# Kernel tuning notes

Measured on AMD Instinct MI355X. Metric: run time of the kernel, lower is better.

Reference implementation:

```python
"""Two layers of a hybrid bidirectional encoder trunk, applied with shared weights to two request groups.

Layer l uses token mixer (l mod 2): 0 = sliding-window grouped-query attention (|i-j| <= 128) with a learned
per-head sink logit and partial rotary; 1 = bidirectional multi-scale retention (RetNet) in chunkwise-recurrent form.
Each layer is a macaron: x += 0.5*post(FFN1(pre(x))); x += post(mixer(pre(x))); x += 0.5*post(FFN2(pre(x))),
with sandwich RMSNorms around every sub-layer.
Inputs : x_prompt (BATCH, SEQ, D_MODEL), x_sample (DEC_BATCH, DEC_SEQ, D_MODEL), weights.
Outputs: (y_prompt (BATCH, SEQ, D_MODEL), y_sample (DEC_BATCH, DEC_SEQ, D_MODEL)).
"""
import jax, jax.numpy as jnp
from jax import lax
import numpy as np


D_MODEL = 1024
BATCH = 8
SEQ = 2048
DEPTH = 2
DEC_BATCH = 4
DEC_SEQ = 4096

N_MIXERS = 2
N_ATTN_LAYERS = (DEPTH + 1) // 2
N_RET_LAYERS = DEPTH // 2
HEAD_DIM = 64
N_HEADS = D_MODEL // HEAD_DIM
N_KV_HEADS = 4
GROUP = N_HEADS // N_KV_HEADS
WINDOW = 128
BLOCK = 128
ROT_DIM = HEAD_DIM // 4
ROPE_THETA = 500000.0
Q_DIM = N_HEADS * HEAD_DIM
KV_DIM = N_KV_HEADS * HEAD_DIM
QKV_DIM = Q_DIM + 2 * KV_DIM
RET_HEADS = 4
RET_QK_DIM = D_MODEL // RET_HEADS
RET_V_TOTAL = 2 * D_MODEL
RET_V_DIM = RET_V_TOTAL // RET_HEADS
RET_IN_DIM = 2 * D_MODEL + 2 * RET_V_TOTAL
RET_THETA = 10000.0
CHUNK = 128
D_FF = 2816
FFN_RESIDUAL = 0.5
NORM_EPS = 1e-6


def rmsnorm(x, g):
    x32 = x.astype(jnp.float32)
    y = x32 * lax.rsqrt(jnp.mean(x32 * x32, axis=-1, keepdims=True) + NORM_EPS)
    return (y * g.astype(jnp.float32)).astype(x.dtype)


def rotary(x, n_rot, theta):
    L = x.shape[1]
    half = n_rot // 2
    inv_freq = theta ** (-jnp.arange(half, dtype=jnp.float32) / half)
    ang = jnp.arange(L, dtype=jnp.float32)[:, None] * inv_freq[None, :]
    cos = jnp.cos(ang)[None, :, None, :]
    sin = jnp.sin(ang)[None, :, None, :]
    xr = x[..., :n_rot].astype(jnp.float32)
    x1, x2 = xr[..., :half], xr[..., half:]
    rot = jnp.concatenate([x1 * cos - x2 * sin, x2 * cos + x1 * sin], axis=-1)
    return jnp.concatenate([rot.astype(x.dtype), x[..., n_rot:]], axis=-1)


def swiglu(h, w_in, w_out):
    gate, up = jnp.split(h @ w_in, 2, axis=-1)
    return (jax.nn.silu(gate) * up) @ w_out


def windowed_gqa(h, w_qkv, w_o, sink):
    B, L, _ = h.shape
    nb = L // BLOCK
    qkv = h @ w_qkv
    q = qkv[..., :Q_DIM].reshape(B, L, N_HEADS, HEAD_DIM)
    k = qkv[..., Q_DIM:Q_DIM + KV_DIM].reshape(B, L, N_KV_HEADS, HEAD_DIM)
    v = qkv[..., Q_DIM + KV_DIM:].reshape(B, L, N_KV_HEADS, HEAD_DIM)
    q = rotary(q, ROT_DIM, ROPE_THETA)
    k = rotary(k, ROT_DIM, ROPE_THETA)
    qb = q.reshape(B, nb, BLOCK, N_KV_HEADS, GROUP, HEAD_DIM)
    pad = ((0, 0), (BLOCK, BLOCK), (0, 0), (0, 0))
    kp = jnp.pad(k, pad).reshape(B, nb + 2, BLOCK, N_KV_HEADS, HEAD_DIM)
    vp = jnp.pad(v, pad).reshape(B, nb + 2, BLOCK, N_KV_HEADS, HEAD_DIM)
    kb = jnp.concatenate([kp[:, :-2], kp[:, 1:-1], kp[:, 2:]], axis=2)
    vb = jnp.concatenate([vp[:, :-2], vp[:, 1:-1], vp[:, 2:]], axis=2)
    s = jnp.einsum('bnqgrd,bnkgd->bngrqk', qb, kb).astype(jnp.float32) * (HEAD_DIM ** -0.5)
    qi = jnp.arange(BLOCK)
    kj = jnp.arange(3 * BLOCK)
    rel = kj[None, :] - BLOCK - qi[:, None]
    kpos = jnp.arange(nb)[:, None] * BLOCK + kj[None, :] - BLOCK
    valid = (jnp.abs(rel) <= WINDOW)[None] & ((kpos >= 0) & (kpos < L))[:, None, :]
    s = jnp.where(valid[None, :, None, None], s, -jnp.inf)
    sink_l = sink.astype(jnp.float32).reshape(N_KV_HEADS, GROUP)[None, None, :, :, None, None]
    m = jnp.maximum(jnp.max(s, axis=-1, keepdims=True), sink_l)
    p = jnp.exp(s - m)
    denom = jnp.sum(p, axis=-1, keepdims=True) + jnp.exp(sink_l - m)
    p = (p / denom).astype(vb.dtype)
    o = jnp.einsum('bngrqk,bnkgd->bnqgrd', p, vb).reshape(B, L, Q_DIM)
    return o @ w_o


def retention_direction(q, k, v, log_gamma, strict):
    B, L, H, dk = q.shape
    dv = v.shape[-1]
    nc = L // CHUNK
    i = jnp.arange(CHUNK, dtype=jnp.float32)
    diff = i[:, None] - i[None, :]
    mask = (diff > 0) if strict else (diff >= 0)
    decay = jnp.where(mask[None], jnp.exp(log_gamma[:, None, None] * jnp.maximum(diff, 0.0)[None]), 0.0)
    qc = q.reshape(B, nc, CHUNK, H, dk)
    kc = k.reshape(B, nc, CHUNK, H, dk)
    vc = v.reshape(B, nc, CHUNK, H, dv)
    s = jnp.einsum('bnihd,bnjhd->bnhij', qc, kc) * decay
    intra = jnp.einsum('bnhij,bnjhe->bnihe', s, vc)
    q_decay = jnp.exp(log_gamma[None, :] * (i[:, None] + 1.0))
    k_decay = jnp.exp(log_gamma[None, :] * (CHUNK - 1.0 - i)[:, None])
    chunk_decay = jnp.exp(log_gamma * CHUNK)

    def step(state, xs):
        qn, kn, vn = xs
        cross = jnp.einsum('bihd,bhde->bihe', qn, state) * q_decay[None, :, :, None]
        state = chunk_decay[None, :, None, None] * state + jnp.einsum(
            'bjhd,bjhe->bhde', kn * k_decay[None, :, :, None], vn)
        return state, cross

    state0 = jnp.zeros((B, H, dk, dv), jnp.float32)
    _, cross = lax.scan(step, state0, (jnp.moveaxis(qc, 1, 0), jnp.moveaxis(kc, 1, 0), jnp.moveaxis(vc, 1, 0)))
    out = intra + jnp.moveaxis(cross, 0, 1)
    return out.reshape(B, L, H, dv)


def retention(h, w_in, w_o, decay_fwd, decay_bwd):
    B, L, _ = h.shape
    proj = h @ w_in
    q = proj[..., :D_MODEL].reshape(B, L, RET_HEADS, RET_QK_DIM)
    k = proj[..., D_MODEL:2 * D_MODEL].reshape(B, L, RET_HEADS, RET_QK_DIM)
    v = proj[..., 2 * D_MODEL:2 * D_MODEL + RET_V_TOTAL].reshape(B, L, RET_HEADS, RET_V_DIM)
    g = proj[..., 2 * D_MODEL + RET_V_TOTAL:]
    q = rotary(q, RET_QK_DIM, RET_THETA).astype(jnp.float32)
    k = rotary(k, RET_QK_DIM, RET_THETA).astype(jnp.float32) * (RET_QK_DIM ** -0.5)
    v = v.astype(jnp.float32)
    lg_f = jax.nn.log_sigmoid(decay_fwd.astype(jnp.float32))
    lg_b = jax.nn.log_sigmoid(decay_bwd.astype(jnp.float32))
    y_f = retention_direction(q, k, v, lg_f, False)
    y_b = jnp.flip(retention_direction(jnp.flip(q, 1), jnp.flip(k, 1), jnp.flip(v, 1), lg_b, True), 1)
    y = y_f + y_b
    y = y * lax.rsqrt(jnp.mean(y * y, axis=-1, keepdims=True) + NORM_EPS)
    y = y.reshape(B, L, RET_V_TOTAL).astype(h.dtype)
    return (jax.nn.silu(g) * y) @ w_o


def trunk(x, norm_gains, ffn_w_in, ffn_w_out, attn_w_qkv, attn_w_o, attn_sink,
          ret_w_in, ret_w_o, ret_decay_fwd, ret_decay_bwd):
    for l in range(DEPTH):
        g = norm_gains[l]
        x = x + FFN_RESIDUAL * rmsnorm(swiglu(rmsnorm(x, g[0]), ffn_w_in[l, 0], ffn_w_out[l, 0]), g[1])
        h = rmsnorm(x, g[2])
        if l % N_MIXERS == 0:
            a = l // N_MIXERS
            mix = windowed_gqa(h, attn_w_qkv[a], attn_w_o[a], attn_sink[a])
        else:
            r = l // N_MIXERS
            mix = retention(h, ret_w_in[r], ret_w_o[r], ret_decay_fwd[r], ret_decay_bwd[r])
        x = x + rmsnorm(mix, g[3])
        x = x + FFN_RESIDUAL * rmsnorm(swiglu(rmsnorm(x, g[4]), ffn_w_in[l, 1], ffn_w_out[l, 1]), g[5])
    return x


def setup_inputs(seed: int = 0) -> dict:
    key = jax.random.key(seed)
    ks = jax.random.split(key, 14)
    f32 = jnp.float32
    base = 1.0 - 2.0 ** (-5.0 - np.arange(RET_HEADS))
    decay_logit = jnp.asarray(np.log(base / (1.0 - base)).astype(np.float32))[None, :]
    return {
        'x_prompt': jax.random.normal(ks[0], (BATCH, SEQ, D_MODEL), f32),
        'x_sample': jax.random.normal(ks[1], (DEC_BATCH, DEC_SEQ, D_MODEL), f32),
        'norm_gains': 1.0 + 0.05 * jax.random.normal(ks[2], (DEPTH, 6, D_MODEL), f32),
        'ffn_w_in': jax.random.normal(ks[3], (DEPTH, 2, D_MODEL, 2 * D_FF), f32) * D_MODEL ** -0.5,
        'ffn_w_out': jax.random.normal(ks[4], (DEPTH, 2, D_FF, D_MODEL), f32) * D_FF ** -0.5,
        'attn_w_qkv': jax.random.normal(ks[5], (N_ATTN_LAYERS, D_MODEL, QKV_DIM), f32) * D_MODEL ** -0.5,
        'attn_w_o': jax.random.normal(ks[6], (N_ATTN_LAYERS, Q_DIM, D_MODEL), f32) * Q_DIM ** -0.5,
        'attn_sink': 0.5 * jax.random.normal(ks[7], (N_ATTN_LAYERS, N_HEADS), f32),
        'ret_w_in': jax.random.normal(ks[8], (N_RET_LAYERS, D_MODEL, RET_IN_DIM), f32) * D_MODEL ** -0.5,
        'ret_w_o': jax.random.normal(ks[9], (N_RET_LAYERS, RET_V_TOTAL, D_MODEL), f32) * RET_V_TOTAL ** -0.5,
        'ret_decay_fwd': decay_logit + 0.01 * jax.random.normal(ks[10], (N_RET_LAYERS, RET_HEADS), f32),
        'ret_decay_bwd': decay_logit + 0.01 * jax.random.normal(ks[11], (N_RET_LAYERS, RET_HEADS), f32),
    }


def reference(x_prompt, x_sample, norm_gains, ffn_w_in, ffn_w_out, attn_w_qkv, attn_w_o, attn_sink,
              ret_w_in, ret_w_o, ret_decay_fwd, ret_decay_bwd):
    y_prompt = trunk(x_prompt, norm_gains, ffn_w_in, ffn_w_out, attn_w_qkv, attn_w_o, attn_sink,
                     ret_w_in, ret_w_o, ret_decay_fwd, ret_decay_bwd)
    y_sample = trunk(x_sample, norm_gains, ffn_w_in, ffn_w_out, attn_w_qkv, attn_w_o, attn_sink,
                     ret_w_in, ret_w_o, ret_decay_fwd, ret_decay_bwd)
    return (y_prompt, y_sample)
```

## Files before the change

kernel.hip:

```cpp
#include <hip/hip_runtime.h>
#include <hip/hip_cooperative_groups.h>
#include <cstdio>
namespace cg = cooperative_groups;

#ifndef DUPMASK
#define DUPMASK 0
#endif
#ifndef PROBE_P
#define PROBE_P 23
#endif
#ifndef ONE_LAUNCH
#define ONE_LAUNCH 1
#endif

#define LAS __attribute__((address_space(3)))
#define DI __device__ __forceinline__
typedef unsigned short bf16_t;
typedef short bf16x8 __attribute__((ext_vector_type(8)));
typedef short s16x4 __attribute__((ext_vector_type(4)));
typedef float f32x4 __attribute__((ext_vector_type(4)));
typedef float f32x16 __attribute__((ext_vector_type(16)));
typedef unsigned u32x4 __attribute__((ext_vector_type(4)));
typedef unsigned u32x2 __attribute__((ext_vector_type(2)));

// ... 380 lines not shown
  }
}
DI void transpose8(float (&v)[8], int lane) { tstage8<4>(v, lane); tstage8<2>(v, lane); tstage8<1>(v, lane); }
struct PhRetIn {
  unsigned char* ws; const char* H; int rb; int K;
  DI bool next(int i, Unit& u) const { int L = i * (int)gridDim.x + (int)blockIdx.x; if (L >= 1024) return false;
    const char* W = (const char*)(ws + OFF_MIX_IN);
    if (L < 512) { tile_remap(L, 64, 8, u.pm, u.pn); u.seg = 0; u.a = H + (size_t)(rb + u.pm * 256) * 2048; u.b = W + (size_t)u.pn * (512 * 1024); }
    else { L -= 512; tile_remap(L, 8, 64, u.pm, u.pn); u.pm += 4; u.seg = 1; u.a = W + (size_t)(1024 + u.pm * 256) * 2048; u.b = H + (size_t)(rb + u.pn * 256) * 2048; }
    return true; }
  DI void epi(const Acc& acc, const Unit& u, int wr, int wc, int fr, int fq, LAS unsigned char* lds) const {
    unsigned char* w2 = ws; asm volatile("" : "+s"(w2));
    bf16_t* qr = (bf16_t*)(w2 + OFF_BIG); bf16_t* kr = (bf16_t*)(w2 + OFF_BIG + 32 * MiB); bf16_t* kT = (bf16_t*)(w2 + OFF_BIG + 64 * MiB); bf16_t* vT = (bf16_t*)(w2 + OFF_BIG + 96 * MiB);
    const float* cosR = (const float*)(w2 + OFF_COSR); const float* sinR = (const float*)(w2 + OFF_SINR); const float* cosRT = (const float*)(w2 + OFF_COSRT); const float* sinRT = (const float*)(w2 + OFF_SINRT);
    if (u.seg == 0) {
      const bool isq = u.pn < 4; const float sc = isq ? 1.0f : 0.0625f;
      bf16_t* base = isq ? qr : kr; const int hd = isq ? u.pn : u.pn - 4;
      const int d0 = wc * 32 + 8 * fq;
      const unsigned fo = (unsigned)hd * 65536u + (unsigned)(d0 >> 4) * 1024u + (unsigned)((d0 >> 3) & 1) * 512u;
#pragma unroll
      for (int ai = 0; ai < 2; ++ai)
#pragma unroll
        for (int m = 0; m < 4; ++m) {
          const int rl = u.pm * 256 + ai * 128 + wr * 64 + m * 16 + fr; const int pos = tok_pos(rb + rl);
          const unsigned to = (unsigned)(pos * 128 + d0) * 4u; const f32x4 c0 = ldf4(cosR, to), c1 = ldf4(cosR, to + 16u);
          const f32x4 s0 = ldf4(sinR, to), s1 = ldf4(sinR, to + 16u);
          const f32x4 a0 = acc[ai][0][m][0], a1 = acc[ai][0][m][1], b0 = acc[ai][1][m][0], b1 = acc[ai][1][m][1];
          const f32x4 x0 = (a0 * c0 - b0 * s0) * sc, x1 = (a1 * c1 - b1 * s1) * sc, y0 = (b0 * c0 + a0 * s0) * sc, y1 = (b1 * c1 + a1 * s1) * sc;
          const unsigned ro = fo + (unsigned)(rl >> 7) * 262144u + (unsigned)((rl >> 5) & 3) * 16384u + (unsigned)(rl & 31) * 16u;
          st16(base, ro, pk8(x0, x1));
          st16(base, ro + 8192u, pk8(y0, y1));
          if (!isq) {
            float vx[8] = {x0[0], x0[1], x0[2], x0[3], x1[0], x1[1], x1[2], x1[3]}, vy[8] = {y0[0], y0[1], y0[2], y0[3], y1[0], y1[1], y1[2], y1[3]};
            const int lane = fq * 16 + fr;
            transpose8(vx, lane); transpose8(vy, lane);
            const int tl = rl & ~7, dk = d0 + (fr & 7);
            const unsigned kro = (unsigned)((tl >> 7) * 4 + hd) * 65536u + (unsigned)(dk >> 5) * 8192u + (unsigned)((tl & 127) >> 4) * 1024u + (unsigned)((tl >> 3) & 1) * 512u + (unsigned)(dk & 31) * 16u;
            st16(kT, kro, pk8((f32x4){vx[0], vx[1], vx[2], vx[3]}, (f32x4){vx[4], vx[5], vx[6], vx[7]}));
            st16(kT, kro + 4u * 8192u, pk8((f32x4){vy[0], vy[1], vy[2], vy[3]}, (f32x4){vy[4], vy[5], vy[6], vy[7]}));
          }
          __builtin_amdgcn_sched_barrier(0);
        }
    } else if (u.pm < 4) {
      const int tl0 = u.pn * 256 + wc * 32 + 8 * fq;
#pragma unroll
      for (int m = 0; m < 4; ++m) {
        const int d = wr * 64 + m * 16 + fr;
#pragma unroll
        for (int bj = 0; bj < 2; ++bj) {
          const int tl = tl0 + bj * 128; const int pos = tok_pos(rb + tl);
          const unsigned to = (unsigned)(d * 4096 + pos) * 4u; const f32x4 c0 = ldf4(cosRT, to), c1 = ldf4(cosRT, to + 16u);
          const f32x4 s0 = ldf4(sinRT, to), s1 = ldf4(sinRT, to + 16u);
          const f32x4 a0 = acc[0][bj][m][0], a1 = acc[0][bj][m][1], b0 = acc[1][bj][m][0], b1 = acc[1][bj][m][1];
          const f32x4 x0 = (a0 * c0 - b0 * s0) * 0.0625f, x1 = (a1 * c1 - b1 * s1) * 0.0625f, y0 = (b0 * c0 + a0 * s0) * 0.0625f, y1 = (b1 * c1 + a1 * s1) * 0.0625f;
          const unsigned ro = (unsigned)((tl >> 7) * 4 + u.pm) * 65536u + (unsigned)(d >> 5) * 8192u + (unsigned)((tl & 127) >> 4) * 1024u + (unsigned)((tl >> 3) & 1) * 512u + (unsigned)(d & 31) * 16u;
          st16(kT, ro, pk8(x0, x1));
          st16(kT, ro + 4u * 8192u, pk8(y0, y1));
          __builtin_amdgcn_sched_barrier(0);
        }
      }
    } else {
#pragma unroll
      for (int ai = 0; ai < 2; ++ai)
#pragma unroll
        for (int m = 0; m < 4; ++m) {
          const int row = (u.pm - 4) * 256 + ai * 128 + wr * 64 + m * 16 + fr;
#pragma unroll
          for (int bj = 0; bj < 2; ++bj) {
            const int tl = u.pn * 256 + bj * 128 + wc * 32 + 8 * fq;
            const unsigned ro = (unsigned)((tl >> 7) * 4 + (row >> 9)) * 131072u + (unsigned)((row & 511) >> 5) * 8192u + (unsigned)((tl & 127) >> 4) * 1024u + (unsigned)((tl >> 3) & 1) * 512u + (unsigned)(row & 31) * 16u;
            st16(vT, ro, pk8(acc[ai][bj][m][0], acc[ai][bj][m][1]));
          }
        }
    }
  }
};
struct PhGate {
  const char* H; const char* W; bf16_t* y; const float* ss; int rb; int K;
  DI bool next(int i, Unit& u) const { const int L = i * (int)gridDim.x + (int)blockIdx.x; if (L >= 512) return false; tile_remap(L, 64, 8, u.pm, u.pn); u.seg = 0;
    u.a = H + (size_t)(rb + u.pm * 256) * 2048; u.b = W + (size_t)(4096 + u.pn * 256) * 2048; return true; }
  DI void epi(const Acc& acc, const Unit& u, int wr, int wc, int fr, int fq, LAS unsigned char* lds) const {
    const int hd = u.pn >> 1;
#pragma unroll
    for (int ai = 0; ai < 2; ++ai)
#pragma unroll
      for (int m = 0; m < 4; ++m) {
        const int rl = u.pm * 256 + ai * 128 + wr * 64 + m * 16 + fr;
        const unsigned so = (unsigned)(rl * 4 + hd) * 64u;
        const f32x4 p0 = ldf4(ss, so);
        const float rs = __builtin_amdgcn_rsqf((p0[0] + p0[1]) * (1.0f / 512.0f) + 1e-6f);
#pragma unroll
        for (int bj = 0; bj < 2; ++bj) {
          const unsigned yo = (unsigned)(rl * 2048 + u.pn * 256 + bj * 128 + wc * 32 + 8 * fq) * 2u;
          const u32x4 yv = *(const u32x4*)((const char*)y + yo);
          f32x4 v0, v1;
          v0[0] = silu_f(acc[ai][bj][m][0][0]) * bf_lo(yv.x) * rs; v0[1] = silu_f(acc[ai][bj][m][0][1]) * bf_hi(yv.x) * rs;
          v0[2] = silu_f(acc[ai][bj][m][0][2]) * bf_lo(yv.y) * rs; v0[3] = silu_f(acc[ai][bj][m][0][3]) * bf_hi(yv.y) * rs;
          v1[0] = silu_f(acc[ai][bj][m][1][0]) * bf_lo(yv.z) * rs; v1[1] = silu_f(acc[ai][bj][m][1][1]) * bf_hi(yv.z) * rs;
          v1[2] = silu_f(acc[ai][bj][m][1][2]) * bf_lo(yv.w) * rs; v1[3] = silu_f(acc[ai][bj][m][1][3]) * bf_hi(yv.w) * rs;
          st16(y, yo, pk8(v0, v1));
          __builtin_amdgcn_sched_barrier(0);
        }
      }
  }
};

DI void convert_mat(LAS float* tile, const float* src, int K, int N, bf16_t* dst, int ffn_in_mode, int wave_s) {
  const int tid = tid_fresh(wave_s), tk = K >> 6, tn = N >> 6;
  for (int t = blockIdx.x; t < tk * tn; t += gridDim.x) {
    const int kb = t % tk, nb = t / tk;
#pragma unroll
    for (int i = 0; i < 2; ++i) {
      const int r = (tid >> 4) + 32 * i, c = (tid & 15) * 4;
      const f32x4 v = *(const f32x4*)(src + (size_t)(kb * 64 + r) * N + nb * 64 + c);
      tile[r * 65 + c] = v[0]; tile[r * 65 + c + 1] = v[1]; tile[r * 65 + c + 2] = v[2]; tile[r * 65 + c + 3] = v[3];
    }
    __syncthreads();
    {
      const int n = tid >> 3, k0 = (tid & 7) * 8;
      float v[8];
#pragma unroll
      for (int j = 0; j < 8; ++j) v[j] = tile[(k0 + j) * 65 + n];
      int no = nb * 64 + n;
      if (ffn_in_mode) { const int half = no >= DFF ? 1 : 0; const int np = no - half * DFF; no = 256 * (np >> 7) + 128 * half + (np & 127); }
      u32x4 w; w.x = cvt_pk_bf16(v[0], v[1]); w.y = cvt_pk_bf16(v[2], v[3]); w.z = cvt_pk_bf16(v[4], v[5]); w.w = cvt_pk_bf16(v[6], v[7]);
      *(u32x4*)(dst + (size_t)no * K + kb * 64 + k0) = w;
    }
    __syncthreads();
  }
}
DI void convert_layer(LAS unsigned char* lds, const Params& p, int layer) {
  LAS float* tile = (LAS float*)lds;
  bf16_t* w = (bf16_t*)p.ws;
  for (int i = 0; i < 2; ++i) {
    convert_mat(tile, p.ffn_in + (size_t)(layer * 2 + i) * DM * 2 * DFF, DM, 2 * DFF, (bf16_t*)(p.ws + i * SZ_FFN_IN), 1, p.wave_s);
    convert_mat(tile, p.ffn_out + (size_t)(layer * 2 + i) * DFF * DM, DFF, DM, (bf16_t*)(p.ws + OFF_FFN_OUT0 + i * SZ_FFN_OUT), 0, p.wave_s);
  }
  if (layer == 0) {
    convert_mat(tile, p.wqkv, DM, 1536, (bf16_t*)(p.ws + OFF_MIX_IN), 0, p.wave_s);
    convert_mat(tile, p.wao, DM, DM, (bf16_t*)(p.ws + OFF_MIX_OUT), 0, p.wave_s);
  } else {
    convert_mat(tile, p.wret_in, DM, 6144, (bf16_t*)(p.ws + OFF_MIX_IN), 0, p.wave_s);
    convert_mat(tile, p.wret_o, 2048, DM, (bf16_t*)(p.ws + OFF_MIX_OUT), 0, p.wave_s);
  }
  (void)w;
}
DI void build_tables(const Params& p) {
  float* cosA = (float*)(p.ws + OFF_COSA); float* sinA = (float*)(p.ws + OFF_SINA);
  float* cosR = (float*)(p.ws + OFF_COSR); float* sinR = (float*)(p.ws + OFF_SINR);
  float* cosRT = (float*)(p.ws + OFF_COSRT); float* sinRT = (float*)(p.ws + OFF_SINRT);
  const int gt = blockIdx.x * 512 + tid_fresh(p.wave_s), gn = gridDim.x * 512;
  for (int e = gt; e < 4096 * 136; e += gn) {
    int pos, i; float invf;
    const bool isA = e < 4096 * 8;
    if (isA) { pos = e >> 3; i = e & 7; invf = exp2f(-(float)i * (18.931568569324174f / 8.0f)); }
    else { const int e2 = e - 4096 * 8; pos = e2 >> 7; i = e2 & 127; invf = exp2f(-(float)i * (13.287712379549449f / 128.0f)); }
    const double rev = (double)pos * (double)invf * 0.15915494309189535;
    const float fr = (float)(rev - rint(rev));
    const float c = __builtin_amdgcn_cosf(fr), s = __builtin_amdgcn_sinf(fr);
    if (isA) { cosA[e] = c; sinA[e] = s; }
    else { cosR[pos * 128 + i] = c; sinR[pos * 128 + i] = s; cosRT[i * 4096 + pos] = c; sinRT[i * 4096 + pos] = s; }
  }
}

DI void load_bf8(const bf16_t* p, float* v) { const u32x4 w = *(const u32x4*)p; v[0] = bf_lo(w.x); v[1] = bf_hi(w.x); v[2] = bf_lo(w.y); v[3] = bf_hi(w.y); v[4] = bf_lo(w.z); v[5] = bf_hi(w.z); v[6] = bf_lo(w.w); v[7] = bf_hi(w.w); }
DI void load_f8(const float* p, float* v) { const f32x4 a = *(const f32x4*)p, b = *(const f32x4*)(p + 4); v[0] = a[0]; v[1] = a[1]; v[2] = a[2]; v[3] = a[3]; v[4] = b[0]; v[5] = b[1]; v[6] = b[2]; v[7] = b[3]; }
DI void store_f8(float* p, const float* v) { *(f32x4*)p = (f32x4){v[0], v[1], v[2], v[3]}; *(f32x4*)(p + 4) = (f32x4){v[4], v[5], v[6], v[7]}; }
DI void store_bf8(bf16_t* p, const float* v) { u32x4 w; w.x = cvt_pk_bf16(v[0], v[1]); w.y = cvt_pk_bf16(v[2], v[3]); w.z = cvt_pk_bf16(v[4], v[5]); w.w = cvt_pk_bf16(v[6], v[7]); *(u32x4*)p = w; }

template <int MODE, bool FIRST, bool DRY = false>
DI void norm_phase(const Params& p, const float* gpost, float scale, const float* gpre) {
  bf16_t* hf = (bf16_t*)p.out;
  const int tidn = tid_fresh(p.wave_s); const int wid = tidn >> 6, lane = tidn & 63;
  for (int row = blockIdx.x * 8 + wid; row < T; row += gridDim.x * 8) {
    const float* xsrc = (MODE == 0 || FIRST) ? (row < TH ? p.xp + (size_t)row * DM : p.xs + (size_t)(row - TH) * DM) : p.out + (size_t)row * DM;
    float x[16];
    load_f8(xsrc + lane * 8, x); load_f8(xsrc + 512 + lane * 8, x + 8);
    if (MODE != 0) {
      float f[16], gp[16];
      load_bf8(hf + (size_t)row * DM + lane * 8, f); load_bf8(hf + (size_t)row * DM + 512 + lane * 8, f + 8);
      load_f8(gpost + lane * 8, gp); load_f8(gpost + 512 + lane * 8, gp + 8);
      float ss = 0.f;
#pragma unroll
      for (int j = 0; j < 16; ++j) ss += f[j] * f[j];
      ss = wave_sum(ss, lane);
      const float rs = __builtin_amdgcn_rsqf(ss * (1.0f / 1024.0f) + 1e-6f) * scale;
#pragma unroll
      for (int j = 0; j < 16; ++j) x[j] += f[j] * rs * gp[j];
      if (!DRY || rs == 12345.678f) { store_f8(p.out + (size_t)row * DM + lane * 8, x); store_f8(p.out + (size_t)row * DM + 512 + lane * 8, x + 8); }
    }
    if (MODE != 2) {
      float g[16];
      load_f8(gpre + lane * 8, g); load_f8(gpre + 512 + lane * 8, g + 8);
      float ss = 0.f;
#pragma unroll
      for (int j = 0; j < 16; ++j) ss += x[j] * x[j];
      ss = wave_sum(ss, lane);
      const float rs = __builtin_amdgcn_rsqf(ss * (1.0f / 1024.0f) + 1e-6f);
      float h[16];
#pragma unroll
      for (int j = 0; j < 16; ++j) h[j] = x[j] * rs * g[j];
      if (!DRY || rs == 12345.678f) { store_bf8(hf + (size_t)row * DM + lane * 8, h); store_bf8(hf + (size_t)row * DM + 512 + lane * 8, h + 8); }
    }
  }
}

DI void attn_phase(const Params& p) {
  const bf16_t* q = (const bf16_t*)(p.ws + OFF_BIG); const bf16_t* k = (const bf16_t*)(p.ws + OFF_BIG + 64 * MiB);
  const bf16_t* vT = (const bf16_t*)(p.ws + OFF_BIG + 80 * MiB); bf16_t* o = (bf16_t*)(p.ws + OFF_BIG + 96 * MiB);
  const int tida = tid_fresh(p.wave_s); const int w = tida >> 6, lane = tida & 63, r = lane & 31, h = lane >> 5;
  for (int item = blockIdx.x; item < 1024; item += gridDim.x) {
    const int g = item & 3, qb = item >> 2;
    const int t0 = qb * 128 + (w & 3) * 32, head0 = g * 4 + 2 * (w >> 2);
    const int s0 = t0 < TH ? (t0 & ~2047) : (t0 & ~4095), s1 = s0 + (t0 < TH ? 2048 : 4096);
    bf16x8 qf[2][4];
    float mrun[2], lrun[2];
    f32x16 o0[2], o1[2];
#pragma unroll
    for (int hh = 0; hh < 2; ++hh) {
#pragma unroll
      for (int s = 0; s < 4; ++s) qf[hh][s] = ldg16(q, (unsigned)((((head0 + hh) * 1024 + (t0 >> 5)) * 4 + s) * 64 + lane) * 16u);
      mrun[hh] = p.sink[head0 + hh]; lrun[hh] = 1.0f;
#pragma unroll
      for (int i = 0; i < 16; ++i) { o0[hh][i] = 0.f; o1[hh][i] = 0.f; }
    }
    const int ka_ = s0 - t0 + 128, kb_ = (s1 - t0 + 128) >> 5;
    const int kt_lo = ka_ > 0 ? (ka_ >> 5) : 0, kt_hi = kb_ < 9 ? kb_ : 9;
    bf16x8 kf[4], vf[4];
    {
      const int ks0 = t0 - 128 + 32 * kt_lo;
      const unsigned kofs0 = (unsigned)(((g * 1024 + (ks0 >> 5)) * 4) * 64 + lane) * 16u;
#pragma unroll
      for (int st = 0; st < 4; ++st) { kf[st] = ldg16(k, kofs0 + 1024u * st); vf[st] = ldg16(vT, kofs0 + 1024u * st); }
    }
    for (int kt = kt_lo; kt < kt_hi; ++kt) {
      const int ks = t0 - 128 + 32 * kt;
      const int ksn = kt + 1 < kt_hi ? ks + 32 : ks;
      const unsigned nofs = (unsigned)(((g * 1024 + (ksn >> 5)) * 4) * 64 + lane) * 16u;
      f32x16 s[2];
#pragma unroll
      for (int hh = 0; hh < 2; ++hh) {
#pragma unroll
        for (int i = 0; i < 16; ++i) s[hh][i] = 0.f;
#pragma unroll
        for (int st = 0; st < 4; ++st) s[hh] = MFMA32(kf[st], qf[hh][st], s[hh]);
      }
      asm volatile("" : "+v"(s[0]), "+v"(s[1]) :: "memory");
#pragma unroll
      for (int st = 0; st < 4; ++st) kf[st] = ldg16(k, nofs + 1024u * st);
      bf16x8 pb[2][2];
#pragma unroll
      for (int hh = 0; hh < 2; ++hh) {
        float mx = -INFINITY;
#pragma unroll
        for (int i = 0; i < 16; ++i) {
          const int d = (ks + (i & 3) + 8 * (i >> 2) + 4 * h) - (t0 + r);
          const bool valid = d >= -128 && d <= 128;
          s[hh][i] = valid ? s[hh][i] : -INFINITY; mx = fmaxf(mx, s[hh][i]);
        }
        mx = fmaxf(mx, shx(mx, lane, 32));
        const float mnew = fmaxf(mrun[hh], mx);
        const float alpha = __expf(mrun[hh] - mnew);
        float psum = 0.f;
#pragma unroll
        for (int i = 0; i < 16; ++i) { const float pe = __expf(s[hh][i] - mnew); s[hh][i] = pe; psum += pe; }
        psum += shx(psum, lane, 32);
        lrun[hh] = lrun[hh] * alpha + psum; mrun[hh] = mnew;
#pragma unroll
        for (int i = 0; i < 16; ++i) { o0[hh][i] *= alpha; o1[hh][i] *= alpha; }
        pb[hh][0] = pack8(s[hh], 0); pb[hh][1] = pack8(s[hh], 1);
      }
#pragma unroll
      for (int hh = 0; hh < 2; ++hh) {
        o0[hh] = MFMA32(vf[0], pb[hh][0], o0[hh]);
        o0[hh] = MFMA32(vf[1], pb[hh][1], o0[hh]);
        o1[hh] = MFMA32(vf[2], pb[hh][0], o1[hh]);
        o1[hh] = MFMA32(vf[3], pb[hh][1], o1[hh]);
      }
      asm volatile("" : "+v"(o0[0]), "+v"(o1[0]), "+v"(o0[1]), "+v"(o1[1]) :: "memory");
#pragma unroll
      for (int st = 0; st < 4; ++st) vf[st] = ldg16(vT, nofs + 1024u * st);
    }
#pragma unroll
    for (int hh = 0; hh < 2; ++hh) {
      const float inv = 1.0f / lrun[hh];
      bf16_t* op = o + (size_t)(t0 + r) * 1024 + (head0 + hh) * 64 + 4 * h;
#pragma unroll
      for (int gq = 0; gq < 4; ++gq) {
        u32x2 a, b;
        a.x = cvt_pk_bf16(o0[hh][4 * gq] * inv, o0[hh][4 * gq + 1] * inv); a.y = cvt_pk_bf16(o0[hh][4 * gq + 2] * inv, o0[hh][4 * gq + 3] * inv);
        b.x = cvt_pk_bf16(o1[hh][4 * gq] * inv, o1[hh][4 * gq + 1] * inv); b.y = cvt_pk_bf16(o1[hh][4 * gq + 2] * inv, o1[hh][4 * gq + 3] * inv);
        *(u32x2*)(op + 8 * gq) = a; *(u32x2*)(op + 32 + 8 * gq) = b;
      }
    }
  }
}

DI float log2_gamma(float x) { return -__builtin_amdgcn_logf(1.0f + __builtin_amdgcn_exp2f(-1.4426950408889634f * x)); }
#define EX2(x) __builtin_amdgcn_exp2f(x)
DI bf16x8 scale_frag(bf16x8 a, float a0, float a1, int jbase) {
  const u32x4 w = __builtin_bit_cast(u32x4, a); u32x4 o;
  const float b = a0 + a1 * (float)jbase;
  o.x = rne_pk(bf_lo(w.x) * EX2(b), bf_hi(w.x) * EX2(b + a1));
  o.y = rne_pk(bf_lo(w.y) * EX2(b + 2.f * a1), bf_hi(w.y) * EX2(b + 3.f * a1));
  o.z = rne_pk(bf_lo(w.z) * EX2(b + 4.f * a1), bf_hi(w.z) * EX2(b + 5.f * a1));
  o.w = rne_pk(bf_lo(w.w) * EX2(b + 6.f * a1), bf_hi(w.w) * EX2(b + 7.f * a1));
  return __builtin_bit_cast(bf16x8, o);
}
DI void lds_barrier() {
  asm volatile("s_waitcnt lgkmcnt(0)" ::: "memory"); __builtin_amdgcn_s_barrier(); asm volatile("" ::: "memory"); }
DI bf16x8 scale_tab(bf16x8 v, const LAS float* d) {
  const f32x4 d0 = *(const LAS f32x4*)d, d1 = *(const LAS f32x4*)(d + 4);
  const u32x4 wv = __builtin_bit_cast(u32x4, v); u32x4 o;
  o.x = cvt_pk_bf16(bf_lo(wv.x) * d0[0], bf_hi(wv.x) * d0[1]); o.y = cvt_pk_bf16(bf_lo(wv.y) * d0[2], bf_hi(wv.y) * d0[3]);
  o.z = cvt_pk_bf16(bf_lo(wv.z) * d1[0], bf_hi(wv.z) * d1[1]); o.w = cvt_pk_bf16(bf_lo(wv.w) * d1[2], bf_hi(wv.w) * d1[3]);
  return __builtin_bit_cast(bf16x8, o);
}
template <bool XW, int PASS, bool RMW>
DI void scan_pass(const bf16_t* qr, const bf16_t* kT, const bf16_t* vT, bf16_t* y, LAS bf16_t* Sb, LAS float* kdec, LAS unsigned char* vimg,
                  int tids, int lane, int r, int h, int w, int et, int dq, int icol, int nc,
                  unsigned qoff0, unsigned vaoff0, unsigned kboff0, unsigned yoff0, float lgf, float lgb) {
  constexpr int SBE = 64 * 264;
  constexpr int pass = PASS;
  {
    f32x16 st0, st1, st2, st3;
#pragma unroll
    for (int i = 0; i < 16; ++i) { st0[i] = 0.f; st1[i] = 0.f; st2[i] = 0.f; st3[i] = 0.f; }
    const float lg = pass == 0 ? lgf : lgb;
    const float cd = EX2(lg * 128.0f);
    const float qd = pass == 0 ? EX2(lgf * (float)(icol + 1)) : EX2(lgb * (float)(128 - icol));
    int pbuf = 0;
    if (tids < 128) kdec[tids] = EX2(lg * (float)(PASS == 0 ? 127 - tids : tids));
    __syncthreads();
    bf16x8 qf[16], vr[2], kb0[8], kb1[8];
    u32x2 ovn[8];
#pragma unroll
    for (int gq = 0; gq < 8; ++gq) { ovn[gq].x = 0u; ovn[gq].y = 0u; }
    {
      const int c0 = pass == 0 ? 0 : nc - 1, c1 = pass == 0 ? 1 : nc - 2;
      if constexpr (XW) {
#pragma unroll
        for (int s = 0; s < 16; ++s) qf[s] = ldg16(qr, qoff0 + (unsigned)c0 * 262144u + 1024u * s);
        if constexpr (PASS == 1 && RMW) {
#pragma unroll
          for (int gq = 0; gq < 8; ++gq) ovn[gq] = *(const u32x2*)((const char*)y + (yoff0 + (unsigned)c0 * 524288u + 64u * (gq >> 2) + 16u * (gq & 3)));
        }
      }
#pragma unroll
      for (int s = 0; s < 8; ++s) { if constexpr (!XW) { kb0[s] = ldg16(kT, kboff0 + (unsigned)c0 * 262144u + 1024u * s); kb1[s] = ldg16(kT, kboff0 + 8192u + (unsigned)c0 * 262144u + 1024u * s); } }
#pragma unroll
      for (int t = 0; t < 2; ++t) {
        const int sv = 2 * dq + t;
        const bf16x8 raw = ldg16(vT, vaoff0 + (unsigned)c0 * 524288u + 1024u * sv);
        *(LAS bf16x8*)(vimg + et * 8192 + sv * 1024 + lane * 16) = scale_tab(raw, kdec + 16 * sv + 8 * h);
        vr[t] = ldg16(vT, vaoff0 + (unsigned)c1 * 524288u + 1024u * sv);
      }
      lds_barrier();
    }
    for (int cc = 0; cc < nc; ++cc) {
      const int c = pass == 0 ? cc : nc - 1 - cc;
      const int k1 = cc + 1 < nc ? cc + 1 : nc - 1, k2 = cc + 2 < nc ? cc + 2 : nc - 1;
      const int cn = pass == 0 ? k1 : nc - 1 - k1, cnn = pass == 0 ? k2 : nc - 1 - k2;
      if constexpr (XW) {
        const unsigned yb = yoff0 + (unsigned)c * 524288u;
        f32x16 yc0, yc1;
#pragma unroll
        for (int i = 0; i < 16; ++i) { yc0[i] = 0.f; yc1[i] = 0.f; }
        const LAS bf16_t* sp = Sb + pbuf * SBE + r * 264 + 8 * h;
#pragma unroll
        for (int sb = 0; sb < 8; ++sb) {
          bf16x8 a0[2], a1[2];
#pragma unroll
          for (int k = 0; k < 2; ++k) { a0[k] = *(const LAS bf16x8*)(sp + 16 * (2 * sb + k)); a1[k] = *(const LAS bf16x8*)(sp + 32 * 264 + 16 * (2 * sb + k)); }
#pragma unroll
          for (int k = 0; k < 2; ++k) { yc0 = MFMA32(a0[k], qf[2 * sb + k], yc0); yc1 = MFMA32(a1[k], qf[2 * sb + k], yc1); }
        }
        asm volatile("" : "+v"(yc0), "+v"(yc1) :: "memory");
#pragma unroll
        for (int s = 0; s < 16; ++s) qf[s] = ldg16(qr, qoff0 + (unsigned)cn * 262144u + 1024u * s);
        const float qe = cc > 0 ? qd : 0.f;
#pragma unroll
        for (int gq = 0; gq < 4; ++gq) {
          u32x2 a; a.x = cvt_pk_bf16(bf_lo(ovn[gq].x) + qe * yc0[4 * gq], bf_hi(ovn[gq].x) + qe * yc0[4 * gq + 1]); a.y = cvt_pk_bf16(bf_lo(ovn[gq].y) + qe * yc0[4 * gq + 2], bf_hi(ovn[gq].y) + qe * yc0[4 * gq + 3]);
          *(u32x2*)((char*)y + (yb + 16u * gq)) = a;
          u32x2 c2; c2.x = cvt_pk_bf16(bf_lo(ovn[4 + gq].x) + qe * yc1[4 * gq], bf_hi(ovn[4 + gq].x) + qe * yc1[4 * gq + 1]); c2.y = cvt_pk_bf16(bf_lo(ovn[4 + gq].y) + qe * yc1[4 * gq + 2], bf_hi(ovn[4 + gq].y) + qe * yc1[4 * gq + 3]);
          *(u32x2*)((char*)y + (yb + 64u + 16u * gq)) = c2;
        }
        if constexpr (PASS == 1 && RMW) {
          const unsigned ybn = yoff0 + (unsigned)cn * 524288u;
#pragma unroll
          for (int gq = 0; gq < 8; ++gq) ovn[gq] = *(const u32x2*)((const char*)y + (ybn + 64u * (gq >> 2) + 16u * (gq & 3)));
        }
      }
      if constexpr (!XW) {
#pragma unroll
        for (int i = 0; i < 16; ++i) { st0[i] *= cd; st1[i] *= cd; st2[i] *= cd; st3[i] *= cd; }
#pragma unroll
        for (int sb = 0; sb < 2; ++sb) {
          bf16x8 a0[4], a1[4];
#pragma unroll
          for (int k = 0; k < 4; ++k) { a0[k] = *(const LAS bf16x8*)(vimg + (cc & 1) * 16384 + (4 * sb + k) * 1024 + lane * 16); a1[k] = *(const LAS bf16x8*)(vimg + (cc & 1) * 16384 + 8192 + (4 * sb + k) * 1024 + lane * 16); }
#pragma unroll
          for (int k = 0; k < 4; ++k) { st0 = MFMA32(a0[k], kb0[4 * sb + k], st0); st1 = MFMA32(a1[k], kb0[4 * sb + k], st1); st2 = MFMA32(a0[k], kb1[4 * sb + k], st2); st3 = MFMA32(a1[k], kb1[4 * sb + k], st3); }
          asm volatile("" : "+v"(st0), "+v"(st1), "+v"(st2), "+v"(st3) :: "memory");
#pragma unroll
          for (int k = 0; k < 4; ++k) { kb0[4 * sb + k] = ldg16(kT, kboff0 + (unsigned)cn * 262144u + 1024u * (4 * sb + k)); kb1[4 * sb + k] = ldg16(kT, kboff0 + 8192u + (unsigned)cn * 262144u + 1024u * (4 * sb + k)); }
        }
      }
#pragma unroll
      for (int t = 0; t < 2; ++t) {
        const int sv = 2 * dq + t;
        *(LAS bf16x8*)(vimg + ((cc + 1) & 1) * 16384 + et * 8192 + sv * 1024 + lane * 16) = scale_tab(vr[t], kdec + 16 * sv + 8 * h);
        vr[t] = ldg16(vT, vaoff0 + (unsigned)cnn * 524288u + 1024u * sv);
      }
      if constexpr (!XW) {
        LAS bf16_t* sw = Sb + (pbuf ^ 1) * SBE + (4 * h) * 264 + 64 * (w - 4) + r;
#pragma unroll
        for (int i = 0; i < 16; ++i) {
          const int eo = ((i & 3) + 8 * (i >> 2)) * 264;
          const unsigned pa = cvt_pk_bf16(st0[i], st1[i]), pb = cvt_pk_bf16(st2[i], st3[i]);
          sw[eo] = (bf16_t)(pa & 0xffffu); sw[eo + 32 * 264] = (bf16_t)(pa >> 16);
          sw[eo + 32] = (bf16_t)(pb & 0xffffu); sw[eo + 32 + 32 * 264] = (bf16_t)(pb >> 16);
        }
      }
      lds_barrier();
      pbuf ^= 1;
    }
  }
}
template <bool XW>
DI void scan_item(const bf16_t* qr, const bf16_t* kT, const bf16_t* vT, bf16_t* y, bf16_t* yb, int mode, LAS bf16_t* Sb, LAS float* kdec, LAS unsigned char* vimg,
                  int tids, int lane, int r, int h, int w, int et, int dq, int icol, int nc,
                  unsigned qoff0, unsigned vaoff0, unsigned kboff0, unsigned yoff0, float lgf, float lgb) {
  if (mode != 2) scan_pass<XW, 0, true>(qr, kT, vT, y, Sb, kdec, vimg, tids, lane, r, h, w, et, dq, icol, nc, qoff0, vaoff0, kboff0, yoff0, lgf, lgb);
  if (mode == 0) scan_pass<XW, 1, true>(qr, kT, vT, y, Sb, kdec, vimg, tids, lane, r, h, w, et, dq, icol, nc, qoff0, vaoff0, kboff0, yoff0, lgf, lgb);
  if (mode == 2) scan_pass<XW, 1, false>(qr, kT, vT, yb, Sb, kdec, vimg, tids, lane, r, h, w, et, dq, icol, nc, qoff0, vaoff0, kboff0, yoff0, lgf, lgb);
}
DI void scan_phase(LAS unsigned char* lds, const Params& p, int half) {
  const bf16_t* qr = (const bf16_t*)(p.ws + OFF_BIG);
  const bf16_t* kT = (const bf16_t*)(p.ws + OFF_BIG + 64 * MiB); const bf16_t* vT = (const bf16_t*)(p.ws + OFF_BIG + 96 * MiB);
  bf16_t* y = (bf16_t*)(p.ws + OFF_BIG + 160 * MiB);
  LAS bf16_t* Sb = (LAS bf16_t*)lds;
  LAS float* kdec = (LAS float*)(lds + 69632);
  LAS unsigned char* vimg = lds + 70656;
  const int L = half == 0 ? 2048 : 4096, nc = L / 128, npairs = half == 0 ? 32 : 16, per_xcd = npairs / 8;
  const int tids = tid_fresh(p.wave_s); const int w = p.wave_s, lane = tids & 63, r = lane & 31, h = lane >> 5, ib = w & 3, et = w >> 2, dq = w & 3;
  for (int i = tids; i < 2 * 64 * 264 / 2; i += 512) ((LAS unsigned*)lds)[i] = 0u;
  __syncthreads();
  bf16_t* yb = (bf16_t*)((char*)p.out + 64 * MiB);
  for (int bb = blockIdx.x; bb < 256; bb += gridDim.x) {
    const int jx = bb >> 3;
    int pair, sl, mode;
    if (half == 0) { pair = (bb & 7) * per_xcd + (jx >> 3); sl = jx & 7; mode = 0; }
    else { pair = (bb & 7) * per_xcd + (jx >> 4); sl = jx & 7; mode = 1 + ((jx >> 3) & 1); }
    const int hd = pair & 3, sq = pair >> 2;
    const float lgf = log2_gamma(p.dec_f[hd]), lgb = log2_gamma(p.dec_b[hd]);
    const int icol = 32 * ib + r;
    const int ch0 = sq * (L / 128);
    const unsigned qoff0 = (unsigned)(ch0 * 4 + hd) * 65536u + (unsigned)ib * 16384u + (unsigned)lane * 16u;
    const unsigned vaoff0 = (unsigned)(ch0 * 4 + hd) * 131072u + (unsigned)(2 * sl + et) * 8192u + (unsigned)lane * 16u;
    const unsigned kboff0 = (unsigned)(ch0 * 4 + hd) * 65536u + (unsigned)(w < 4 ? 0 : 2 * (w - 4)) * 8192u + (unsigned)lane * 16u;
    const unsigned yoff0 = (unsigned)((sq * L + icol) * 2048 + hd * 512 + 64 * sl + 4 * h) * 2u;
    if (w < 4) scan_item<true>(qr, kT, vT, y, yb, mode, Sb, kdec, vimg, tids, lane, r, h, w, et, dq, icol, nc, qoff0, vaoff0, kboff0, yoff0, lgf, lgb);
    else scan_item<false>(qr, kT, vT, y, yb, mode, Sb, kdec, vimg, tids, lane, r, h, w, et, dq, icol, nc, qoff0, vaoff0, kboff0, yoff0, lgf, lgb);
  }
}

template <bool DRY, bool H1>
DI void intra_phase(LAS unsigned char* lds, const Params& p) {
  const bf16_t* qr = (const bf16_t*)(p.ws + OFF_BIG); const bf16_t* kr = (const bf16_t*)(p.ws + OFF_BIG + 32 * MiB);
  const bf16_t* vT = (const bf16_t*)(p.ws + OFF_BIG + 96 * MiB);
  bf16_t* y = (bf16_t*)(p.ws + OFF_BIG + 160 * MiB); float* ss = (float*)(p.ws + OFF_SS);
  LAS unsigned char* Pimg = lds;
  const int tidi = tid_fresh(p.wave_s); const int w = tidi >> 6, lane = tidi & 63, r = lane & 31, h = lane >> 5, ib = w & 3, wh = w >> 2;
  const bf16_t* yb = (const bf16_t*)((const char*)p.out + 64 * MiB);
  for (int item = blockIdx.x; item < 512; item += gridDim.x) {
    const int hd = item & 3, tb = (item >> 2) * 128;
    const float lgf = log2_gamma(p.dec_f[hd]), lgb = log2_gamma(p.dec_b[hd]);
    const int icol = 32 * ib + r;
    {
      bf16x8 qf[16];
      const unsigned qo = (unsigned)(item) * 65536u + (unsigned)ib * 16384u + (unsigned)lane * 16u;
#pragma unroll
      for (int s = 0; s < 16; ++s) qf[s] = ldg16(qr, qo + 1024u * s);
#pragma unroll
      for (int jj = 0; jj < 2; ++jj) {
        const int jt = 2 * wh + jj;
        f32x16 pt;
#pragma unroll
        for (int i = 0; i < 16; ++i) pt[i] = 0.f;
        const unsigned ko = (unsigned)(item) * 65536u + (unsigned)jt * 16384u + (unsigned)lane * 16u;
#pragma unroll
        for (int s = 0; s < 16; ++s) pt = MFMA32(ldg16(kr, ko + 1024u * s), qf[s], pt);
#pragma unroll
        for (int gq = 0; gq < 4; ++gq) {
          float f[4];
#pragma unroll
          for (int e = 0; e < 4; ++e) {
            const int df = icol - (32 * jt + 8 * gq + 4 * h + e);
            f[e] = pt[4 * gq + e] * EX2(df >= 0 ? lgf * (float)df : lgb * (float)(-df));
          }
          u32x2 a; a.x = rne_pk(f[0], f[1]); a.y = rne_pk(f[2], f[3]);
          *(LAS u32x2*)(Pimg + icol * 272 + (32 * jt + 8 * gq + 4 * h) * 2) = a;
        }
      }
    }
    __syncthreads();
    {
      bf16x8 pf[8];
#pragma unroll
      for (int s = 0; s < 8; ++s) pf[s] = *(const LAS bf16x8*)(Pimg + icol * 272 + (16 * s + 8 * h) * 2);
      float sq2 = 0.f;
      const unsigned vo = (unsigned)(item) * 131072u + (unsigned)(8 * wh) * 8192u + (unsigned)lane * 16u;
      const unsigned yo = (unsigned)((tb + icol) * 2048 + hd * 512 + 256 * wh + 4 * h) * 2u;
      bf16x8 va[2][8]; u32x2 yold[2][4], yol2[2][4];
#pragma unroll
      for (int gq = 0; gq < 4; ++gq) { yol2[0][gq] = (u32x2){0u, 0u}; yol2[1][gq] = (u32x2){0u, 0u}; }
#pragma unroll
      for (int s = 0; s < 8; ++s) va[0][s] = ldg16(vT, vo + 1024u * s);
#pragma unroll
      for (int gq = 0; gq < 4; ++gq) { yold[0][gq] = *(const u32x2*)((const char*)y + (yo + 16u * gq)); if constexpr (H1) yol2[0][gq] = *(const u32x2*)((const char*)yb + (yo + 16u * gq)); }
#pragma unroll
      for (int t = 0; t < 8; ++t) {
        if (t < 7) {
#pragma unroll
          for (int s = 0; s < 8; ++s) va[(t + 1) & 1][s] = ldg16(vT, vo + (unsigned)(t + 1) * 8192u + 1024u * s);
#pragma unroll
          for (int gq = 0; gq < 4; ++gq) { yold[(t + 1) & 1][gq] = *(const u32x2*)((const char*)y + (yo + 64u * (t + 1) + 16u * gq)); if constexpr (H1) yol2[(t + 1) & 1][gq] = *(const u32x2*)((const char*)yb + (yo + 64u * (t + 1) + 16u * gq)); }
        }
        f32x16 yt;
#pragma unroll
        for (int i = 0; i < 16; ++i) yt[i] = 0.f;
#pragma unroll
        for (int s = 0; s < 8; ++s) yt = MFMA32(va[t & 1][s], pf[s], yt);
#pragma unroll
        for (int gq = 0; gq < 4; ++gq) {
          const u32x2 ov = yold[t & 1][gq], o2 = yol2[t & 1][gq];
          const float v0 = bf_lo(ov.x) + bf_lo(o2.x) + yt[4 * gq], v1 = bf_hi(ov.x) + bf_hi(o2.x) + yt[4 * gq + 1], v2 = bf_lo(ov.y) + bf_lo(o2.y) + yt[4 * gq + 2], v3 = bf_hi(ov.y) + bf_hi(o2.y) + yt[4 * gq + 3];
          sq2 += v0 * v0 + v1 * v1 + v2 * v2 + v3 * v3;
          u32x2 a; a.x = cvt_pk_bf16(v0, v1); a.y = cvt_pk_bf16(v2, v3); if (!DRY || v0 == 12345.678f) *(u32x2*)((char*)y + (yo + 64u * t + 16u * gq)) = a;
        }
        __builtin_amdgcn_sched_barrier(0);
      }
      sq2 += shx(sq2, lane, 32);
// ... 154 lines not shown
```

Measured before the change: 3.824 ms.

## Split retention state update across all waves, skip interior masks, batch gate loads

The retention scan's state-update MFMA work, previously done only by the four non-XW waves with four accumulators each, is now spread across all eight waves with two accumulators each. Every wave loads one K-block slice and writes its own column slice of the state buffer. This halves per-wave register pressure and balances MFMA load, but the XW waves now also carry state-update work on top of their query work. Separately, the sliding-window attention skips the mask computation on interior key tiles (only kt 0 and 8 are masked), and the SwiGLU gate epilogue issues all y and sum-of-squares loads before the math, with one scheduling barrier instead of one per store.

```diff
diff --git a/kernel.hip b/kernel.hip
--- a/kernel.hip
+++ b/kernel.hip
@@ -486,26 +486,33 @@
   DI void epi(const Acc& acc, const Unit& u, int wr, int wc, int fr, int fq, LAS unsigned char* lds) const {
     const int hd = u.pn >> 1;
 #pragma unroll
-    for (int ai = 0; ai < 2; ++ai)
+    for (int ai = 0; ai < 2; ++ai) {
+      u32x4 yv[4][2]; f32x4 p0[4];
 #pragma unroll
       for (int m = 0; m < 4; ++m) {
         const int rl = u.pm * 256 + ai * 128 + wr * 64 + m * 16 + fr;
-        const unsigned so = (unsigned)(rl * 4 + hd) * 64u;
-        const f32x4 p0 = ldf4(ss, so);
-        const float rs = __builtin_amdgcn_rsqf((p0[0] + p0[1]) * (1.0f / 512.0f) + 1e-6f);
+        p0[m] = ldf4(ss, (unsigned)(rl * 4 + hd) * 64u);
+#pragma unroll
+        for (int bj = 0; bj < 2; ++bj) yv[m][bj] = *(const u32x4*)((const char*)y + (unsigned)(rl * 2048 + u.pn * 256 + bj * 128 + wc * 32 + 8 * fq) * 2u);
+      }
+#pragma unroll
+      for (int m = 0; m < 4; ++m) {
+        const int rl = u.pm * 256 + ai * 128 + wr * 64 + m * 16 + fr;
+        const float rs = __builtin_amdgcn_rsqf((p0[m][0] + p0[m][1]) * (1.0f / 512.0f) + 1e-6f);
 #pragma unroll
         for (int bj = 0; bj < 2; ++bj) {
           const unsigned yo = (unsigned)(rl * 2048 + u.pn * 256 + bj * 128 + wc * 32 + 8 * fq) * 2u;
-          const u32x4 yv = *(const u32x4*)((const char*)y + yo);
+          const u32x4 w4 = yv[m][bj];
           f32x4 v0, v1;
-          v0[0] = silu_f(acc[ai][bj][m][0][0]) * bf_lo(yv.x) * rs; v0[1] = silu_f(acc[ai][bj][m][0][1]) * bf_hi(yv.x) * rs;
-          v0[2] = silu_f(acc[ai][bj][m][0][2]) * bf_lo(yv.y) * rs; v0[3] = silu_f(acc[ai][bj][m][0][3]) * bf_hi(yv.y) * rs;
-          v1[0] = silu_f(acc[ai][bj][m][1][0]) * bf_lo(yv.z) * rs; v1[1] = silu_f(acc[ai][bj][m][1][1]) * bf_hi(yv.z) * rs;
-          v1[2] = silu_f(acc[ai][bj][m][1][2]) * bf_lo(yv.w) * rs; v1[3] = silu_f(acc[ai][bj][m][1][3]) * bf_hi(yv.w) * rs;
+          v0[0] = silu_f(acc[ai][bj][m][0][0]) * bf_lo(w4.x) * rs; v0[1] = silu_f(acc[ai][bj][m][0][1]) * bf_hi(w4.x) * rs;
+          v0[2] = silu_f(acc[ai][bj][m][0][2]) * bf_lo(w4.y) * rs; v0[3] = silu_f(acc[ai][bj][m][0][3]) * bf_hi(w4.y) * rs;
+          v1[0] = silu_f(acc[ai][bj][m][1][0]) * bf_lo(w4.z) * rs; v1[1] = silu_f(acc[ai][bj][m][1][1]) * bf_hi(w4.z) * rs;
+          v1[2] = silu_f(acc[ai][bj][m][1][2]) * bf_lo(w4.w) * rs; v1[3] = silu_f(acc[ai][bj][m][1][3]) * bf_hi(w4.w) * rs;
           st16(y, yo, pk8(v0, v1));
-          __builtin_amdgcn_sched_barrier(0);
-        }
-      }
+        }
+      }
+      __builtin_amdgcn_sched_barrier(0);
+    }
   }
 };
 
@@ -656,11 +663,16 @@
 #pragma unroll
       for (int hh = 0; hh < 2; ++hh) {
         float mx = -INFINITY;
-#pragma unroll
-        for (int i = 0; i < 16; ++i) {
-          const int d = (ks + (i & 3) + 8 * (i >> 2) + 4 * h) - (t0 + r);
-          const bool valid = d >= -128 && d <= 128;
-          s[hh][i] = valid ? s[hh][i] : -INFINITY; mx = fmaxf(mx, s[hh][i]);
+        if (kt == 0 || kt == 8) {
+#pragma unroll
+          for (int i = 0; i < 16; ++i) {
+            const int d = (ks + (i & 3) + 8 * (i >> 2) + 4 * h) - (t0 + r);
+            const bool valid = d >= -128 && d <= 128;
+            s[hh][i] = valid ? s[hh][i] : -INFINITY; mx = fmaxf(mx, s[hh][i]);
+          }
+        } else {
+#pragma unroll
+          for (int i = 0; i < 16; ++i) mx = fmaxf(mx, s[hh][i]);
         }
         mx = fmaxf(mx, shx(mx, lane, 32));
         const float mnew = fmaxf(mrun[hh], mx);
@@ -727,16 +739,16 @@
   constexpr int SBE = 64 * 264;
   constexpr int pass = PASS;
   {
-    f32x16 st0, st1, st2, st3;
-#pragma unroll
-    for (int i = 0; i < 16; ++i) { st0[i] = 0.f; st1[i] = 0.f; st2[i] = 0.f; st3[i] = 0.f; }
+    f32x16 st0, st1;
+#pragma unroll
+    for (int i = 0; i < 16; ++i) { st0[i] = 0.f; st1[i] = 0.f; }
     const float lg = pass == 0 ? lgf : lgb;
     const float cd = EX2(lg * 128.0f);
     const float qd = pass == 0 ? EX2(lgf * (float)(icol + 1)) : EX2(lgb * (float)(128 - icol));
     int pbuf = 0;
     if (tids < 128) kdec[tids] = EX2(lg * (float)(PASS == 0 ? 127 - tids : tids));
     __syncthreads();
-    bf16x8 qf[16], vr[2], kb0[8], kb1[8];
+    bf16x8 qf[16], vr[2], kb0[8];
     u32x2 ovn[8];
 #pragma unroll
     for (int gq = 0; gq < 8; ++gq) { ovn[gq].x = 0u; ovn[gq].y = 0u; }
@@ -751,7 +763,7 @@
         }
       }
 #pragma unroll
-      for (int s = 0; s < 8; ++s) { if constexpr (!XW) { kb0[s] = ldg16(kT, kboff0 + (unsigned)c0 * 262144u + 1024u * s); kb1[s] = ldg16(kT, kboff0 + 8192u + (unsigned)c0 * 262144u + 1024u * s); } }
+      for (int s = 0; s < 8; ++s) kb0[s] = ldg16(kT, kboff0 + (unsigned)c0 * 262144u + 1024u * s);
 #pragma unroll
       for (int t = 0; t < 2; ++t) {
         const int sv = 2 * dq + t;
@@ -796,20 +808,18 @@
           for (int gq = 0; gq < 8; ++gq) ovn[gq] = *(const u32x2*)((const char*)y + (ybn + 64u * (gq >> 2) + 16u * (gq & 3)));
         }
       }
-      if constexpr (!XW) {
-#pragma unroll
-        for (int i = 0; i < 16; ++i) { st0[i] *= cd; st1[i] *= cd; st2[i] *= cd; st3[i] *= cd; }
-#pragma unroll
-        for (int sb = 0; sb < 2; ++sb) {
-          bf16x8 a0[4], a1[4];
-#pragma unroll
-          for (int k = 0; k < 4; ++k) { a0[k] = *(const LAS bf16x8*)(vimg + (cc & 1) * 16384 + (4 * sb + k) * 1024 + lane * 16); a1[k] = *(const LAS bf16x8*)(vimg + (cc & 1) * 16384 + 8192 + (4 * sb + k) * 1024 + lane * 16); }
-#pragma unroll
-          for (int k = 0; k < 4; ++k) { st0 = MFMA32(a0[k], kb0[4 * sb + k], st0); st1 = MFMA32(a1[k], kb0[4 * sb + k], st1); st2 = MFMA32(a0[k], kb1[4 * sb + k], st2); st3 = MFMA32(a1[k], kb1[4 * sb + k], st3); }
-          asm volatile("" : "+v"(st0), "+v"(st1), "+v"(st2), "+v"(st3) :: "memory");
-#pragma unroll
-          for (int k = 0; k < 4; ++k) { kb0[4 * sb + k] = ldg16(kT, kboff0 + (unsigned)cn * 262144u + 1024u * (4 * sb + k)); kb1[4 * sb + k] = ldg16(kT, kboff0 + 8192u + (unsigned)cn * 262144u + 1024u * (4 * sb + k)); }
-        }
+#pragma unroll
+      for (int i = 0; i < 16; ++i) { st0[i] *= cd; st1[i] *= cd; }
+#pragma unroll
+      for (int sb = 0; sb < 2; ++sb) {
+        bf16x8 a0[4], a1[4];
+#pragma unroll
+        for (int k = 0; k < 4; ++k) { a0[k] = *(const LAS bf16x8*)(vimg + (cc & 1) * 16384 + (4 * sb + k) * 1024 + lane * 16); a1[k] = *(const LAS bf16x8*)(vimg + (cc & 1) * 16384 + 8192 + (4 * sb + k) * 1024 + lane * 16); }
+#pragma unroll
+        for (int k = 0; k < 4; ++k) { st0 = MFMA32(a0[k], kb0[4 * sb + k], st0); st1 = MFMA32(a1[k], kb0[4 * sb + k], st1); }
+        asm volatile("" : "+v"(st0), "+v"(st1) :: "memory");
+#pragma unroll
+        for (int k = 0; k < 4; ++k) kb0[4 * sb + k] = ldg16(kT, kboff0 + (unsigned)cn * 262144u + 1024u * (4 * sb + k));
       }
 #pragma unroll
       for (int t = 0; t < 2; ++t) {
@@ -817,15 +827,13 @@
         *(LAS bf16x8*)(vimg + ((cc + 1) & 1) * 16384 + et * 8192 + sv * 1024 + lane * 16) = scale_tab(vr[t], kdec + 16 * sv + 8 * h);
         vr[t] = ldg16(vT, vaoff0 + (unsigned)cnn * 524288u + 1024u * sv);
       }
-      if constexpr (!XW) {
-        LAS bf16_t* sw = Sb + (pbuf ^ 1) * SBE + (4 * h) * 264 + 64 * (w - 4) + r;
-#pragma unroll
-        for (int i = 0; i < 16; ++i) {
-          const int eo = ((i & 3) + 8 * (i >> 2)) * 264;
-          const unsigned pa = cvt_pk_bf16(st0[i], st1[i]), pb = cvt_pk_bf16(st2[i], st3[i]);
-          sw[eo] = (bf16_t)(pa & 0xffffu); sw[eo + 32 * 264] = (bf16_t)(pa >> 16);
-          sw[eo + 32] = (bf16_t)(pb & 0xffffu); sw[eo + 32 + 32 * 264] = (bf16_t)(pb >> 16);
-        }
+      LAS bf16_t* sw = Sb + (pbuf ^ 1) * SBE + (4 * h) * 264 + 32 * w + r;
+#pragma unroll
+      for (int i = 0; i < 16; ++i) {
+        const int eo = ((i & 3) + 8 * (i >> 2)) * 264;
+        const unsigned pkw = cvt_pk_bf16(st0[i], st1[i]);
+        sw[eo] = (bf16_t)(pkw & 0xffffu);
+        sw[eo + 32 * 264] = (bf16_t)(pkw >> 16);
       }
       lds_barrier();
       pbuf ^= 1;
@@ -863,7 +871,7 @@
     const int ch0 = sq * (L / 128);
     const unsigned qoff0 = (unsigned)(ch0 * 4 + hd) * 65536u + (unsigned)ib * 16384u + (unsigned)lane * 16u;
     const unsigned vaoff0 = (unsigned)(ch0 * 4 + hd) * 131072u + (unsigned)(2 * sl + et) * 8192u + (unsigned)lane * 16u;
-    const unsigned kboff0 = (unsigned)(ch0 * 4 + hd) * 65536u + (unsigned)(w < 4 ? 0 : 2 * (w - 4)) * 8192u + (unsigned)lane * 16u;
+    const unsigned kboff0 = (unsigned)(ch0 * 4 + hd) * 65536u + (unsigned)w * 8192u + (unsigned)lane * 16u;
     const unsigned yoff0 = (unsigned)((sq * L + icol) * 2048 + hd * 512 + 64 * sl + 4 * h) * 2u;
     if (w < 4) scan_item<true>(qr, kT, vT, y, yb, mode, Sb, kdec, vimg, tids, lane, r, h, w, et, dq, icol, nc, qoff0, vaoff0, kboff0, yoff0, lgf, lgb);
     else scan_item<false>(qr, kT, vT, y, yb, mode, Sb, kdec, vimg, tids, lane, r, h, w, et, dq, icol, nc, qoff0, vaoff0, kboff0, yoff0, lgf, lgb);
```

Measured after the change: 3.756 ms. No clear change (-1.8%).
